# Performance work log

Measured on AMD Instinct MI355X. Metric: run time of the kernel, lower is better.

Reference implementation:

```python
"""Hybrid decoder block: pre-RMSNorm -> one combined input projection -> two parallel causal
token mixers (MoBA block-sparse attention, sliding-window GQA with attention sinks), both with
per-head QK RMS-norm and a shared T5 relative-position bias -> per-branch projection to D_MODEL,
per-channel sigmoid-gated merge -> one output projection -> residual; then pre-RMSNorm SwiGLU FFN
-> residual.

Inputs: x (BATCH, SEQ, D_MODEL) float32 plus per-layer weights (leading DEPTH axis) and one
relative-position bias table shared across layers (NUM_BUCKETS, A_HEADS + B_Q_HEADS).
Output: (BATCH, SEQ, D_MODEL).
"""
import math
import jax, jax.numpy as jnp
from jax import lax

D_MODEL = 2048
BATCH = 4
SEQ = 4096
DEPTH = 1

A_HEADS = 8
A_HEAD_DIM = 128
A_WIDTH = A_HEADS * A_HEAD_DIM
MOBA_BLOCK = 256
MOBA_TOPK = 3
MOBA_Q_CHUNK = 32
B_Q_HEADS = 16
B_KV_HEADS = 2
B_HEAD_DIM = 64
B_WIDTH = B_Q_HEADS * B_HEAD_DIM
B_KV_WIDTH = B_KV_HEADS * B_HEAD_DIM
WINDOW = 128
NUM_BUCKETS = 32
MAX_DISTANCE = 128
MAX_EXACT = NUM_BUCKETS // 2
N_BIAS_HEADS = A_HEADS + B_Q_HEADS
D_FF = -(-(8 * D_MODEL) // (3 * 256)) * 256
IN_SPLITS = [A_WIDTH, 2 * A_WIDTH, 3 * A_WIDTH,
             3 * A_WIDTH + B_WIDTH,
             3 * A_WIDTH + B_WIDTH + B_KV_WIDTH,
             3 * A_WIDTH + B_WIDTH + 2 * B_KV_WIDTH,
             3 * A_WIDTH + B_WIDTH + 2 * B_KV_WIDTH + D_MODEL]
IN_WIDTH = 3 * A_WIDTH + B_WIDTH + 2 * B_KV_WIDTH + 2 * D_MODEL
EPS = 1e-6
NEG = -1e30


def rmsnorm(x, g):
    xf = x.astype(jnp.float32)
    y = xf * lax.rsqrt(jnp.mean(xf * xf, axis=-1, keepdims=True) + EPS)
    return y.astype(x.dtype) * g.astype(x.dtype)


def t5_bucket(dist):
    """Unidirectional T5 bucket of distance q_pos - k_pos (int32, >= 0 where valid)."""
    n = jnp.maximum(dist, 0)
    nf = jnp.maximum(n, 1).astype(jnp.float32)
    large = MAX_EXACT + (jnp.log(nf / MAX_EXACT) / math.log(MAX_DISTANCE / MAX_EXACT)
                         * (NUM_BUCKETS - MAX_EXACT)).astype(jnp.int32)
    large = jnp.minimum(large, NUM_BUCKETS - 1)
    return jnp.where(n < MAX_EXACT, n, large)


def moba_attention(q, k, v, table_a):
    """q, k, v: (B, H, S, Dh). Each query attends to its own block (causal) plus the top
    min(3, #fully-past blocks) past blocks chosen by q . mean(k over block)."""
    B_, H, S, Dh = q.shape
    L = MOBA_BLOCK
    nb = -(-S // L)
    s_pad = nb * L
    pad = ((0, 0), (0, 0), (0, s_pad - S), (0, 0))
    kb = jnp.pad(k, pad).reshape(B_, H, nb, L, Dh)
    vb = jnp.pad(v, pad).reshape(B_, H, nb, L, Dh)
    kmean = jnp.mean(kb.astype(jnp.float32), axis=3)
    gate = jnp.einsum('bhsd,bhnd->bhsn', q.astype(jnp.float32), kmean)
    q_blk = jnp.arange(S) // L
    past = jnp.arange(nb)[None, :] < q_blk[:, None]
    gate = jnp.where(past, gate, NEG)
    k_sel = min(MOBA_TOPK, nb)
    _, sel = lax.top_k(gate, k_sel)
    sel_valid = sel < q_blk[:, None]

    C = MOBA_Q_CHUNK
    n_chunks = S // C
    q_ch = q.reshape(B_, H, n_chunks, C, Dh).transpose(2, 0, 1, 3, 4)
    sel_ch = sel.reshape(B_, H, n_chunks, C, k_sel).transpose(2, 0, 1, 3, 4)
    val_ch = sel_valid.reshape(B_, H, n_chunks, C, k_sel).transpose(2, 0, 1, 3, 4)
    b_ix = jnp.arange(B_)[:, None, None, None]
    h_ix = jnp.arange(H)[None, :, None, None]
    offs = jnp.arange(L)
    scale = Dh ** -0.5

    def chunk(args):
        c, qc, selc, validc = args
        q0 = c * C
        qpos = q0 + jnp.arange(C)
        own = q0 // L
        k_g = kb[b_ix, h_ix, selc]
        v_g = vb[b_ix, h_ix, selc]
        k_own = lax.dynamic_index_in_dim(kb, own, axis=2, keepdims=False)
        v_own = lax.dynamic_index_in_dim(vb, own, axis=2, keepdims=False)
        s_sel = jnp.einsum('bhcd,bhcnld->bhcnl', qc, k_g).reshape(B_, H, C, k_sel * L)
        s_own = jnp.einsum('bhcd,bhld->bhcl', qc, k_own)
        kpos_sel = (selc[..., None] * L + offs).reshape(B_, H, C, k_sel * L)
        dist_sel = qpos[None, None, :, None] - kpos_sel
        bias_sel = table_a[t5_bucket(dist_sel), h_ix].astype(jnp.float32)
        dist_own = qpos[:, None] - (own * L + offs)[None, :]
        bias_own = table_a[t5_bucket(dist_own)].transpose(2, 0, 1).astype(jnp.float32)
        mask_sel = jnp.broadcast_to(validc[..., None], (B_, H, C, k_sel, L)).reshape(B_, H, C, k_sel * L)
        mask_own = dist_own >= 0
        l_sel = jnp.where(mask_sel, s_sel.astype(jnp.float32) * scale + bias_sel, NEG)
        l_own = jnp.where(mask_own, s_own.astype(jnp.float32) * scale + bias_own, NEG)
        p = jax.nn.softmax(jnp.concatenate([l_sel, l_own], axis=-1), axis=-1).astype(v.dtype)
        p_sel = p[..., :k_sel * L].reshape(B_, H, C, k_sel, L)
        p_own = p[..., k_sel * L:]
        return (jnp.einsum('bhcnl,bhcnld->bhcd', p_sel, v_g)
                + jnp.einsum('bhcl,bhld->bhcd', p_own, v_own))

    out = lax.map(chunk, (jnp.arange(n_chunks), q_ch, sel_ch, val_ch))
    return out.transpose(1, 2, 0, 3, 4).reshape(B_, H, S, Dh)


def swa_sink_attention(q, k, v, sinks, table_b):
    """q: (B, Hq, S, Dh); k, v: (B, Hkv, S, Dh). Causal window of WINDOW keys (t-W, t],
    banded in WINDOW-sized query blocks, with a learned per-head sink logit in the softmax."""
    B_, Hq, S, Dh = q.shape
    Hkv = k.shape[1]
    G = Hq // Hkv
    W = WINDOW
    nq = S // W
    qb = q.reshape(B_, Hkv, G, nq, W, Dh)
    pad = ((0, 0), (0, 0), (W, 0), (0, 0))
    kp = jnp.pad(k, pad).reshape(B_, Hkv, nq + 1, W, Dh)
    vp = jnp.pad(v, pad).reshape(B_, Hkv, nq + 1, W, Dh)
    kband = jnp.concatenate([kp[:, :, :-1], kp[:, :, 1:]], axis=3)
    vband = jnp.concatenate([vp[:, :, :-1], vp[:, :, 1:]], axis=3)
    s = jnp.einsum('bkgnqd,bknld->bkgnql', qb, kband).astype(jnp.float32) * (Dh ** -0.5)
    qpos = jnp.arange(nq)[:, None] * W + jnp.arange(W)[None, :]
    kpos = jnp.arange(nq)[:, None] * W - W + jnp.arange(2 * W)[None, :]
    dist = qpos[:, :, None] - kpos[:, None, :]
    mask = (dist >= 0) & (dist < W) & (kpos[:, None, :] >= 0)
    bias = table_b[t5_bucket(dist)].astype(jnp.float32)
    bias = bias.transpose(3, 0, 1, 2).reshape(Hkv, G, nq, W, 2 * W)
    logits = jnp.where(mask, s + bias, NEG)
    sink = jnp.broadcast_to(sinks.astype(jnp.float32).reshape(1, Hkv, G, 1, 1, 1),
                            (B_, Hkv, G, nq, W, 1))
    p = jax.nn.softmax(jnp.concatenate([logits, sink], axis=-1), axis=-1)[..., :-1]
    out = jnp.einsum('bkgnql,bknld->bkgnqd', p.astype(v.dtype), vband)
    return out.reshape(B_, Hq, S, Dh)


def setup_inputs(seed: int = 0) -> dict:
    key = jax.random.key(seed)
    ks = jax.random.split(key, 16)

    def nrm(k, shape, scale):
        return jax.random.normal(k, shape, jnp.float32) * scale

    return {
        "x": nrm(ks[0], (BATCH, SEQ, D_MODEL), 1.0),
        "norm1_g": 1.0 + nrm(ks[1], (DEPTH, D_MODEL), 0.02),
        "w_in": nrm(ks[2], (DEPTH, D_MODEL, IN_WIDTH), D_MODEL ** -0.5),
        "q_norm_a": 1.0 + nrm(ks[3], (DEPTH, A_HEAD_DIM), 0.02),
        "k_norm_a": 1.0 + nrm(ks[4], (DEPTH, A_HEAD_DIM), 0.02),
        "q_norm_b": 1.0 + nrm(ks[5], (DEPTH, B_HEAD_DIM), 0.02),
        "k_norm_b": 1.0 + nrm(ks[6], (DEPTH, B_HEAD_DIM), 0.02),
        "rel_bias": nrm(ks[7], (NUM_BUCKETS, N_BIAS_HEADS), 0.5),
        "sinks": nrm(ks[8], (DEPTH, B_Q_HEADS), 0.5),
        "w_branch_a": nrm(ks[9], (DEPTH, A_WIDTH, D_MODEL), A_WIDTH ** -0.5),
        "w_branch_b": nrm(ks[10], (DEPTH, B_WIDTH, D_MODEL), B_WIDTH ** -0.5),
        "w_out": nrm(ks[11], (DEPTH, D_MODEL, D_MODEL), D_MODEL ** -0.5),
        "norm2_g": 1.0 + nrm(ks[12], (DEPTH, D_MODEL), 0.02),
        "w_gate_up": nrm(ks[13], (DEPTH, D_MODEL, 2 * D_FF), D_MODEL ** -0.5),
        "w_down": nrm(ks[14], (DEPTH, D_FF, D_MODEL), D_FF ** -0.5),
    }


def reference(x, norm1_g, w_in, q_norm_a, k_norm_a, q_norm_b, k_norm_b, rel_bias, sinks,
              w_branch_a, w_branch_b, w_out, norm2_g, w_gate_up, w_down):
    B_, S, _ = x.shape
    table_a = rel_bias[:, :A_HEADS]
    table_b = rel_bias[:, A_HEADS:]

    def heads(t, n, d):
        return t.reshape(B_, S, n, d).transpose(0, 2, 1, 3)

    for l in range(DEPTH):
        h = rmsnorm(x, norm1_g[l])
        proj = h @ w_in[l].astype(h.dtype)
        qa, ka, va, qb, kb, vb, ga, gb = jnp.split(proj, IN_SPLITS, axis=-1)
        qa = rmsnorm(heads(qa, A_HEADS, A_HEAD_DIM), q_norm_a[l])
        ka = rmsnorm(heads(ka, A_HEADS, A_HEAD_DIM), k_norm_a[l])
        va = heads(va, A_HEADS, A_HEAD_DIM)
        qb = rmsnorm(heads(qb, B_Q_HEADS, B_HEAD_DIM), q_norm_b[l])
        kb = rmsnorm(heads(kb, B_KV_HEADS, B_HEAD_DIM), k_norm_b[l])
        vb = heads(vb, B_KV_HEADS, B_HEAD_DIM)
        ya = moba_attention(qa, ka, va, table_a).transpose(0, 2, 1, 3).reshape(B_, S, A_WIDTH)
        yb = swa_sink_attention(qb, kb, vb, sinks[l], table_b).transpose(0, 2, 1, 3).reshape(B_, S, B_WIDTH)
        merged = (jax.nn.sigmoid(ga) * (ya @ w_branch_a[l].astype(ya.dtype))
                  + jax.nn.sigmoid(gb) * (yb @ w_branch_b[l].astype(yb.dtype)))
        x = x + merged @ w_out[l].astype(merged.dtype)
        h2 = rmsnorm(x, norm2_g[l])
        g, u = jnp.split(h2 @ w_gate_up[l].astype(h2.dtype), 2, axis=-1)
        x = x + (jax.nn.silu(g) * u) @ w_down[l].astype(h2.dtype)
    return x
```

## Files before the change

kernel.hip:

```cpp
#include <hip/hip_runtime.h>
#include <hip/hip_cooperative_groups.h>
#include <cstdio>
#include <cstdint>
namespace cg = cooperative_groups;

#ifndef DEFER_W
#define DEFER_W 1
#endif
#ifndef P4_FP8
#define P4_FP8 1
#endif
#ifndef MK_N_LAUNCHES
#define MK_N_LAUNCHES 1
#endif

constexpr int DM = 2048, BATCH = 4, SEQ = 4096, M = BATCH * SEQ;
constexpr int AH = 8, AD = 128, AW = 1024, LBLK = 256, NBLK = SEQ / LBLK;
constexpr int BHQ = 16, BKVH = 2, BD = 64, BW = 1024, BKW = 128, WIN = 128;
constexpr int DFF = 5632, INW = 8448, NBH = 24;
constexpr float EPS = 1e-6f, LOG2E = 1.4426950408889634f;
constexpr int TBLW = 132;

constexpr size_t MiB = 1u << 20;
constexpr size_t WS_CTL = 0, WS_TBL = 4096, WS_GNT = 24576  , WS_BAR = 32768, WS_KMEAN = 65536;
// ... 319 lines not shown
    const size_t tstep = 2 * hstep;
    const unsigned ldsw = (unsigned)wid * 1024u;
    const int aoff = lds_byte(wr * 64 + fr, fq * 8), boff = lds_byte(wc * 32 + fr, fq * 8);
#define PG8_SA(b, h) (((b) * 2 + (h)) * HTB)
#define PG8_SB(b, h) ((4 + (b) * 2 + (h)) * HTB)
#define PG8_STAGE(bufoff, gbase, voff) do { _Pragma("unroll") for (int _i = 0; _i < 2; ++_i) \
        __builtin_amdgcn_global_load_lds((const unsigned*)((const char*)(gbase) + (voff)[_i]), (PG8_LAS unsigned*)(lds + (bufoff) + ldsw + _i * 8192), 16, 0, 0); } while (0)
#define PG8_LDA(dst, b, h) do { _Pragma("unroll") for (int m = 0; m < 4; ++m) frag_ld(dst[m], lds + PG8_SA(b, h) + aoff + m * 2048); } while (0)
#define PG8_LDB(dst, b, h) do { _Pragma("unroll") for (int n = 0; n < 2; ++n) frag_ld(dst[n], lds + PG8_SB(b, h) + boff + n * 2048); } while (0)
#define PG8_MMA(ai, bj, At, Bt) do { __builtin_amdgcn_s_setprio(1); _Pragma("unroll") for (int m = 0; m < 4; ++m) _Pragma("unroll") for (int n = 0; n < 2; ++n) \
        acc[ai][bj][m][n] = frag_mma(Bt[n], At[m], acc[ai][bj][m][n]); __builtin_amdgcn_s_setprio(0); } while (0)
#define PG8_WAIT_V(n) asm volatile("s_waitcnt vmcnt(" #n ")" ::: "memory")
#define PG8_WAIT_L(n) asm volatile("s_waitcnt lgkmcnt(" #n ")" ::: "memory")
#define PG8_BAR __builtin_amdgcn_s_barrier()
#define PG8_SCHED __builtin_amdgcn_sched_barrier(0)
    Unit cur, nxt; int ui = 0;
    if (!S.next(0, cur)) return;
    f32x4 acc[2][2][4][2];
#pragma unroll
    for (int a = 0; a < 2; ++a)
#pragma unroll
        for (int b = 0; b < 2; ++b)
#pragma unroll
            for (int m = 0; m < 4; ++m)
#pragma unroll
                for (int n = 0; n < 2; ++n) acc[a][b][m][n] = (f32x4){0.f, 0.f, 0.f, 0.f};
    typedef typename FragSel<FP8>::T FragT;
    FragT At[4], B0[2], B1[2];
    const char* cA = (const char*)g.A + (size_t)cur.pm * tstep; const char* cB = (const char*)g.Bt + (size_t)cur.pn * tstep;
    PG8_STAGE(PG8_SB(0, 0), cB, voffB); PG8_STAGE(PG8_SB(0, 1), cB + hstep, voffB); PG8_STAGE(PG8_SA(0, 0), cA, voffA); PG8_STAGE(PG8_SA(0, 1), cA + hstep, voffA);
    if (wr == 1) PG8_BAR;
    PG8_WAIT_V(2); PG8_BAR;
    PG8_STAGE(PG8_SB(1, 0), cB + kstep, voffB); PG8_STAGE(PG8_SA(1, 0), cA + kstep, voffA); PG8_STAGE(PG8_SB(1, 1), cB + hstep + kstep, voffB);
    PG8_WAIT_V(6); PG8_BAR;
    for (;;) {
        const bool has_next = S.next(ui + 1, nxt);
        const char* nA = has_next ? (const char*)g.A + (size_t)nxt.pm * tstep : cA; const char* nB = has_next ? (const char*)g.Bt + (size_t)nxt.pn * tstep : cB;
        for (int t = 0; t < nt; t += 2) {
            const bool last = (t == nt - 2);
            const char* a1 = cA + (size_t)(t + 1) * kstep;
            const char* a2 = last ? nA : cA + (size_t)(t + 2) * kstep; const char* b2 = last ? nB : cB + (size_t)(t + 2) * kstep;
            const char* a3 = a2 + kstep; const char* b3 = b2 + kstep;
            if constexpr (Epi::HAS_MID) { if (t == Epi::MID_T) { if constexpr (FP8) mma_drain(); E.mid(acc, cur, wr, wc, fr, fq); } }
            PG8_LDB(B0, 0, 0); PG8_LDB(B1, 0, 1); PG8_SCHED; PG8_LDA(At, 0, 0); PG8_STAGE(PG8_SA(1, 1), a1 + hstep, voffA);
            PG8_WAIT_V(8); PG8_WAIT_L(0); PG8_BAR; PG8_MMA(0, 0, At, B0); PG8_MMA(0, 1, At, B1); PG8_BAR; PG8_SCHED;
            PG8_LDA(At, 0, 1); PG8_STAGE(PG8_SB(0, 0), b2, voffB); PG8_STAGE(PG8_SB(0, 1), b2 + hstep, voffB); PG8_STAGE(PG8_SA(0, 0), a2, voffA);
            PG8_WAIT_V(8); PG8_WAIT_L(0); PG8_BAR; PG8_MMA(1, 0, At, B0); PG8_MMA(1, 1, At, B1); PG8_BAR; PG8_SCHED;
            PG8_LDB(B0, 1, 0); PG8_LDB(B1, 1, 1); PG8_SCHED; PG8_LDA(At, 1, 0); PG8_STAGE(PG8_SA(0, 1), a2 + hstep, voffA);
            PG8_WAIT_V(8); PG8_WAIT_L(0); PG8_BAR; PG8_MMA(0, 0, At, B0); PG8_MMA(0, 1, At, B1); PG8_BAR; PG8_SCHED;
            PG8_LDA(At, 1, 1); PG8_STAGE(PG8_SB(1, 0), b3, voffB); PG8_STAGE(PG8_SB(1, 1), b3 + hstep, voffB); PG8_STAGE(PG8_SA(1, 0), a3, voffA);
            PG8_WAIT_V(8); PG8_WAIT_L(0); PG8_BAR; PG8_MMA(1, 0, At, B0); PG8_MMA(1, 1, At, B1); PG8_BAR; PG8_SCHED;
        }
        if constexpr (ALIGN_EPI) { if (wr == 0) PG8_BAR; }
        if constexpr (FP8) mma_drain();
        E(acc, cur, wr, wc, fr, fq);
        if constexpr (Epi::DUP_EPI) { asm volatile("" ::: "memory"); E(acc, cur, wr, wc, fr, fq); }
        if (!has_next) break;
#pragma unroll
        for (int a = 0; a < 2; ++a)
#pragma unroll
            for (int b = 0; b < 2; ++b)
#pragma unroll
                for (int m = 0; m < 4; ++m)
#pragma unroll
                    for (int n = 0; n < 2; ++n) acc[a][b][m][n] = (f32x4){0.f, 0.f, 0.f, 0.f};
        cur = nxt; cA = nA; cB = nB; ++ui;
        if constexpr (ALIGN_EPI) { if (wr == 1) PG8_BAR; }
    }
    PG8_WAIT_V(0);
    if constexpr (!ALIGN_EPI) { if (wr == 0) PG8_BAR; }
    PG8_BAR;
#undef PG8_SA
#undef PG8_SB
#undef PG8_STAGE
#undef PG8_LDA
#undef PG8_LDB
#undef PG8_MMA
#undef PG8_WAIT_V
#undef PG8_WAIT_L
#undef PG8_BAR
#undef PG8_SCHED
}
}

#define LAS __attribute__((address_space(3)))
typedef unsigned short bf16;
typedef short bf16x8 __attribute__((ext_vector_type(8)));
typedef short s16x4 __attribute__((ext_vector_type(4)));
typedef float f32x4 __attribute__((ext_vector_type(4)));
typedef float f32x16 __attribute__((ext_vector_type(16)));
typedef unsigned u32x4 __attribute__((ext_vector_type(4)));
typedef unsigned u32x2 __attribute__((ext_vector_type(2)));
constexpr int NWAVES = 8;
constexpr int RING_BYTES = 131072, LDS_BYTES = 147456;

struct Args {
    const float* in[15]; float* out; unsigned char* ws; int ph_lo, ph_hi, coop, pad;
};
struct Frame {
    LAS unsigned char* lds;
    int tid, lane, wave, vcu, G;
};
using pg8::cvt_pk_bf16; using pg8::bf_lo; using pg8::bf_hi;

__device__ __forceinline__ float wave_sum(float v) {
#pragma unroll
    for (int o = 1; o < 64; o <<= 1) v += __shfl_xor(v, o);
    return v;
}
__device__ __forceinline__ float wave_max(float v) {
#pragma unroll
    for (int o = 1; o < 64; o <<= 1) v = fmaxf(v, __shfl_xor(v, o));
    return v;
}
__device__ __forceinline__ int t5_bucket(int d) {
    if (d < 16) return d;
    const int thr[15] = {19, 21, 24, 27, 31, 35, 40, 46, 52, 59, 67, 77, 87, 99, 113};
    int b = 16;
#pragma unroll
    for (int k = 0; k < 15; ++k) b += (d >= thr[k]) ? 1 : 0;
    return b;
}

template <bool FP8W = false>
__device__ __forceinline__ void p0_transpose_item(const float* W, int ldw, int k0, int n0, bf16* WT, int ldt, int drow0, int koff, const float* kscale, LAS float* scr, int lane) {
    const int kr = lane >> 4, n4 = (lane & 15) * 4;
    f32x4 v[16];
#pragma unroll
    for (int i = 0; i < 16; ++i) v[i] = __builtin_nontemporal_load((const f32x4*)(W + (size_t)(k0 + 4 * i + kr) * ldw + n0 + n4));
    if (kscale) {
#pragma unroll
        for (int i = 0; i < 16; ++i) v[i] = v[i] * kscale[k0 + 4 * i + kr];
    }
#pragma unroll
    for (int i = 0; i < 16; ++i) { LAS float* d = scr + (4 * i + kr) * 65 + n4; d[0] = v[i][0]; d[1] = v[i][1]; d[2] = v[i][2]; d[3] = v[i][3]; }
    asm volatile("s_waitcnt lgkmcnt(0)" ::: "memory");
    const int c = lane & 7;
#pragma unroll
    for (int j = 0; j < 8; ++j) { const int n = (lane >> 3) + 8 * j; const LAS float* s = scr + (8 * c) * 65 + n;
        if constexpr (FP8W) {
            u32x2 o; o.x = pg8::pk4_fp8(s[0 * 65] * 32.f, s[1 * 65] * 32.f, s[2 * 65] * 32.f, s[3 * 65] * 32.f); o.y = pg8::pk4_fp8(s[4 * 65] * 32.f, s[5 * 65] * 32.f, s[6 * 65] * 32.f, s[7 * 65] * 32.f);
            *(u32x2*)((unsigned char*)WT + (size_t)(drow0 + n) * ldt + koff + k0 + 8 * c) = o;
        } else {
        u32x4 o; o.x = cvt_pk_bf16(s[0 * 65], s[1 * 65]); o.y = cvt_pk_bf16(s[2 * 65], s[3 * 65]); o.z = cvt_pk_bf16(s[4 * 65], s[5 * 65]); o.w = cvt_pk_bf16(s[6 * 65], s[7 * 65]);
        *(u32x4*)(WT + (size_t)(drow0 + n) * ldt + koff + k0 + 8 * c) = o; } }
    asm volatile("s_waitcnt lgkmcnt(0)" ::: "memory");
}
__device__ __forceinline__ void p0_weights(const Frame& F, const Args& a, int set, int gw, int NGW) {
    unsigned char* ws = a.ws;
    LAS float* scr = (LAS float*)(F.lds + F.wave * 16640);
    const float* w_in = a.in[2]; const float* w_a = a.in[9]; const float* w_b = a.in[10]; const float* w_out = a.in[11]; const float* g2 = a.in[12]; const float* w_gu = a.in[13]; const float* w_dn = a.in[14];
    constexpr int I_IN = (DM / 64) * (INW / 64), I_AB = (AW / 64) * (DM / 64), I_OUT = (DM / 64) * (DM / 64), I_GU = (DM / 64) * (2 * DFF / 64), I_DN = (DFF / 64) * (DM / 64);
    if (set == 0) {
        for (int it = gw; it < I_IN; it += NGW) {
            const int r = it, nb = INW / 64, kb = r / nb, n0 = (r % nb) * 64, gt = n0 >> 8, nin = n0 & 255;
            if (gt == 11 || gt >= 17) p0_transpose_item<true>(w_in, INW, kb * 64, n0, (bf16*)(ws + WS_WIN8), DM, (gt == 11 ? 0 : gt - 16) * 256 + nin, 0, nullptr, scr, F.lane);
            else p0_transpose_item(w_in, INW, kb * 64, n0, (bf16*)(ws + WS_WIN), DM, (gt < 11 ? gt : gt - 1) * 256 + nin, 0, nullptr, scr, F.lane);
        }
    } else {
        for (int it = gw; it < 2 * I_AB + I_OUT + I_DN + I_GU; it += NGW) {
            int r = it;
            if (r >= 2 * I_AB + I_OUT + I_DN) { r -= 2 * I_AB + I_OUT + I_DN; const int nb = 2 * DFF / 64, kb = r / nb, n0 = (r % nb) * 64;
              const int j = n0 < DFF ? n0 : n0 - DFF, drow = (j / 128) * 256 + (n0 < DFF ? 0 : 128) + (j % 128);
              p0_transpose_item(w_gu, 2 * DFF, kb * 64, n0, (bf16*)(ws + WS_WGU), DM, drow, 0, g2, scr, F.lane); continue; }
            if (r < I_AB) { const int nb = DM / 64, kb = r / nb, n0 = (r % nb) * 64; p0_transpose_item<(P4_FP8 != 0)>(w_a, DM, kb * 64, n0, (bf16*)(ws + WS_WAB), DM, n0, 0, nullptr, scr, F.lane); continue; } r -= I_AB;
            if (r < I_AB) { const int nb = DM / 64, kb = r / nb, n0 = (r % nb) * 64; p0_transpose_item<(P4_FP8 != 0)>(w_b, DM, kb * 64, n0, (bf16*)(ws + WS_WAB), DM, n0, AW, nullptr, scr, F.lane); continue; } r -= I_AB;
            if (r < I_OUT) { const int nb = DM / 64, kb = r / nb, n0 = (r % nb) * 64; p0_transpose_item<true>(w_out, DM, kb * 64, n0, (bf16*)(ws + WS_WOUT), DM, n0, 0, nullptr, scr, F.lane); continue; } r -= I_OUT;
            { const int nb = DM / 64, kb = r / nb, n0 = (r % nb) * 64; p0_transpose_item(w_dn, DM, kb * 64, n0, (bf16*)(ws + WS_WDN), DFF, n0, 0, nullptr, scr, F.lane); }
        }
    }
}
__device__ __forceinline__ void p0_prologue(const Frame& F_, const Args& a, int part) {
    Frame F = F_; F.lane = fresh_lane(); F.tid = F.wave * 64 + F.lane;
    unsigned char* ws = a.ws;
    const int gw = F.vcu * NWAVES + F.wave, NGW = F.G * NWAVES;
    if (part & 1) p0_weights(F, a, 0, gw, NGW);
    if (part & 4) p0_weights(F, a, 1, gw, NGW);
    const float* x = a.in[0]; const float* g1 = a.in[1]; bf16* XN = (bf16*)(ws + WS_RA); unsigned char* XN8 = (unsigned char*)a.out;
    f32x4 gv[8];
#pragma unroll
    for (int j = 0; j < 8; ++j) gv[j] = *((const f32x4*)g1 + F.lane + 64 * j);
    f32x4 vn[8];
    if (!(part & 2)) return;
    if (gw < M) {
#pragma unroll
        for (int j = 0; j < 8; ++j) vn[j] = __builtin_nontemporal_load((const f32x4*)(x + (size_t)gw * DM) + F.lane + 64 * j);
    }
    for (int m = gw; m < M; m += NGW) {
        f32x4 v[8]; float s = 0.f;
#pragma unroll
        for (int j = 0; j < 8; ++j) v[j] = vn[j];
        if (m + NGW < M) {
#pragma unroll
            for (int j = 0; j < 8; ++j) vn[j] = __builtin_nontemporal_load((const f32x4*)(x + (size_t)(m + NGW) * DM) + F.lane + 64 * j);
        }
#pragma unroll
        for (int j = 0; j < 8; ++j) s += (v[j][0] * v[j][0] + v[j][1] * v[j][1]) + (v[j][2] * v[j][2] + v[j][3] * v[j][3]);
        const float rs = __builtin_amdgcn_rsqf(wave_sum(s) * (1.f / DM) + EPS);
        u32x2* o8 = (u32x2*)(XN + (size_t)m * DM) + F.lane; unsigned* o4 = (unsigned*)(XN8 + (size_t)m * DM) + F.lane;
#pragma unroll
        for (int j = 0; j < 8; ++j) { const float y0 = v[j][0] * rs * gv[j][0], y1 = v[j][1] * rs * gv[j][1], y2 = v[j][2] * rs * gv[j][2], y3 = v[j][3] * rs * gv[j][3];
            u32x2 w; w.x = cvt_pk_bf16(y0, y1); w.y = cvt_pk_bf16(y2, y3); o8[64 * j] = w; o4[64 * j] = pg8::pk4_fp8(y0, y1, y2, y3); }
    }
    if (F.vcu == 0 && F.wave == 0) {
        const float* qna = a.in[3]; const float* kna = a.in[4]; const float* qnb = a.in[5]; const float* knb = a.in[6]; const float* rb = a.in[7]; const float* sinks = a.in[8];
        float* tbl = (float*)(ws + WS_TBL); const int l = F.lane;
        { float* gnt = (float*)(ws + WS_GNT); gnt[l] = qna[l]; gnt[64 + l] = qna[64 + l]; gnt[128 + l] = kna[l]; gnt[192 + l] = kna[64 + l]; gnt[256 + l] = qnb[l]; gnt[320 + l] = qnb[l]; gnt[384 + l] = knb[l]; gnt[448 + l] = knb[l]; }
        const float mqa = wave_max(fmaxf(fabsf(qna[l]), fabsf(qna[l + 64]))), mka = wave_max(fmaxf(fabsf(kna[l]), fabsf(kna[l + 64])));
        const float mqb = wave_max(fabsf(qnb[l])), mkb = wave_max(fabsf(knb[l]));
        for (int hh = 0; hh < NBH; ++hh) {
            const float mb = wave_max(rb[(l & 31) * NBH + hh]);
            float bl = (hh < AH ? 11.313708499f * mqa * mka : 8.f * mqb * mkb) + mb;
            if (hh >= AH) bl = fmaxf(bl, sinks[hh - AH]);
            const float BL2 = bl * LOG2E;
            for (int d = l; d <= 128; d += 64) tbl[hh * TBLW + d] = rb[t5_bucket(d) * NBH + hh] * LOG2E - BL2;
            if (l == 0) { tbl[hh * TBLW + 129] = -__builtin_inff(); tbl[hh * TBLW + 130] = hh >= AH ? __builtin_amdgcn_exp2f(sinks[hh - AH] * LOG2E - BL2) : 0.f; tbl[hh * TBLW + 131] = 0.f; }
        }
    }
}

__device__ __forceinline__ void p2_norm(const Frame& F_, const Args& a) {
    Frame F = F_; F.lane = fresh_lane(); F.tid = F.wave * 64 + F.lane;
    unsigned char* ws = a.ws;
    const int lane = F.lane, wave = F.wave;
    for (int u = F.vcu; u < 256; u += F.G) {
        const int type = u & 3, pm = u >> 2;
        if (type <= 2) {
            bf16* T = (bf16*)(ws + (type == 0 ? WS_QA : type == 1 ? WS_KA : WS_QB));
            const float* gn = a.in[type == 0 ? 3 : type == 1 ? 4 : 5];
            const int hd = type == 2 ? 64 : 128; const float qs = type == 0 ? 0.08838834764831845f * LOG2E : type == 2 ? 0.125f * LOG2E : 1.f;
            float gq[16];
#pragma unroll
            for (int j = 0; j < 16; ++j) gq[j] = gn[(lane * 16 + j) & (hd - 1)] * qs;
            float cs[16];
#pragma unroll
            for (int j = 0; j < 16; ++j) cs[j] = 0.f;
            for (int i = 0; i < 32; ++i) {
                bf16* p = T + (size_t)(pm * 256 + wave * 32 + i) * 1024 + lane * 16;
                const u32x4 w0 = *(const u32x4*)p, w1 = *(const u32x4*)(p + 8);
                float v[16];
#pragma unroll
                for (int j = 0; j < 4; ++j) { v[2 * j] = bf_lo(w0[j]); v[2 * j + 1] = bf_hi(w0[j]); v[8 + 2 * j] = bf_lo(w1[j]); v[9 + 2 * j] = bf_hi(w1[j]); }
                float ss = 0.f;
#pragma unroll
                for (int j = 0; j < 16; ++j) ss += v[j] * v[j];
                ss += __shfl_xor(ss, 1); ss += __shfl_xor(ss, 2); if (hd == 128) ss += __shfl_xor(ss, 4);
                const float rs = __builtin_amdgcn_rsqf(ss * (1.f / hd) + EPS);
#pragma unroll
                for (int j = 0; j < 16; ++j) { v[j] = v[j] * rs * gq[j]; cs[j] += v[j]; }
                u32x4 o0, o1;
#pragma unroll
                for (int j = 0; j < 4; ++j) { o0[j] = cvt_pk_bf16(v[2 * j], v[2 * j + 1]); o1[j] = cvt_pk_bf16(v[8 + 2 * j], v[9 + 2 * j]); }
                *(u32x4*)p = o0; *(u32x4*)(p + 8) = o1;
            }
            if (type == 1) {
                LAS float* red = (LAS float*)F.lds;
#pragma unroll
                for (int j = 0; j < 16; ++j) red[wave * 1024 + lane * 16 + j] = cs[j];
                __syncthreads();
                float* km = (float*)(ws + WS_KMEAN); const int b = pm / NBLK, n = pm % NBLK;
                for (int c = F.tid; c < 1024; c += 512) { float s = 0.f;
#pragma unroll
                    for (int w = 0; w < 8; ++w) s += red[w * 1024 + c];
                    km[(size_t)((b * AH + (c >> 7)) * NBLK + n) * AD + (c & 127)] = s * (1.f / LBLK); }
                __syncthreads();
            }
        } else {
            bf16* T = (bf16*)(ws + WS_KB); const float* gn = a.in[6];
            float gq[8];
#pragma unroll
            for (int j = 0; j < 8; ++j) gq[j] = gn[((lane & 7) * 8 + j)];
            for (int i = 0; i < 8; ++i) {
                bf16* p = T + (size_t)(pm * 256 + wave * 32 + i * 4 + (lane >> 4)) * 128 + (lane & 15) * 8;
                const u32x4 w0 = *(const u32x4*)p; float v[8];
#pragma unroll
                for (int j = 0; j < 4; ++j) { v[2 * j] = bf_lo(w0[j]); v[2 * j + 1] = bf_hi(w0[j]); }
                float ss = 0.f;
#pragma unroll
                for (int j = 0; j < 8; ++j) ss += v[j] * v[j];
                ss += __shfl_xor(ss, 1); ss += __shfl_xor(ss, 2); ss += __shfl_xor(ss, 4);
                const float rs = __builtin_amdgcn_rsqf(ss * (1.f / 64) + EPS);
                u32x4 o0;
#pragma unroll
                for (int j = 0; j < 4; ++j) o0[j] = cvt_pk_bf16(v[2 * j] * rs * gq[2 * j], v[2 * j + 1] * rs * gq[2 * j + 1]);
                *(u32x4*)p = o0;
            }
        }
    }
}

namespace att {
__device__ __forceinline__ int crow(int r, int hi) { return (r & 3) + 8 * (r >> 2) + 4 * hi; }
#define KSWZ(row, colB) ((row) * 256 + ((colB) ^ (((row) & 7) << 4)))
#define KSWZ64(row, colB) ((row) * 128 + ((colB) ^ (((row) & 7) << 4)))
__device__ __forceinline__ int v_off(int key, int d, int DB) { return ((key >> 3) * DB + (d >> 5)) * 512 + (key & 7) * 64 + (d & 31) * 2; }
typedef short v4i16_t __attribute__((ext_vector_type(4)));
__device__ __forceinline__ s16x4 vtr(const LAS unsigned char* p) { return __builtin_bit_cast(s16x4, __builtin_amdgcn_ds_read_tr16_b64_v4i16((LAS v4i16_t*)p)); }
__device__ __forceinline__ float swap_add(float v) { auto rr = __builtin_amdgcn_permlane32_swap(__float_as_uint(v), __float_as_uint(v), false, false); return __uint_as_float(rr[0]) + __uint_as_float(rr[1]); }
#define PK4(P, B_, OUT) do { unsigned a0 = cvt_pk_bf16(P[B_ + 0], P[B_ + 1]), a1 = cvt_pk_bf16(P[B_ + 2], P[B_ + 3]);                     \
        unsigned b0 = cvt_pk_bf16(P[B_ + 4], P[B_ + 5]), b1 = cvt_pk_bf16(P[B_ + 6], P[B_ + 7]);                                          \
        auto r0 = __builtin_amdgcn_permlane32_swap(a0, b0, false, false); auto r1 = __builtin_amdgcn_permlane32_swap(a1, b1, false, false); \
        u32x4 w = {r0[0], r1[0], r0[1], r1[1]}; OUT = __builtin_bit_cast(bf16x8, w); } while (0)

constexpr int A_V = 0, A_K = 32768, A_WS = 65536, A_TBL = 65536 + 2048, A_STG = 0;
constexpr int B_WS = 98304, B_TBL = 98304 + 2048, B_STG = 106496;

__device__ __forceinline__ void moba_unit(int tid, int b, int h, int qb, const bf16* QA, const bf16* KA, const bf16* VA, bf16* Y, const float* kmean, const float* tblg, LAS unsigned char* lds) {
    const int wid = __builtin_amdgcn_readfirstlane(tid >> 6), lane = tid & 63, r32 = lane & 31, hi = lane >> 5;
    LAS float* wsf = (LAS float*)(lds + A_WS) + wid * 64; LAS float* tbl = (LAS float*)(lds + A_TBL);
    const size_t rowbase = (size_t)b * SEQ;
    if (tid < TBLW) tbl[tid] = tblg[h * TBLW + tid];
    const bf16* Qw = QA + (rowbase + qb * LBLK + wid * 32 + r32) * AW + h * AD;
    bf16x8 qr[8];
#pragma unroll
    for (int d0 = 0; d0 < 8; ++d0) qr[d0] = *(const bf16x8*)(Qw + d0 * 16 + hi * 8);
    const bf16* Ksrc; const bf16* Vsrc;
    { const int krow = 8 * wid + (lane >> 4), kch = (lane & 15) ^ (krow & 7);
      const int vs = 4 * wid + (lane >> 5), vkey = (vs >> 2) * 8 + ((lane & 31) >> 2), vd = (vs & 3) * 32 + (lane & 3) * 8;
      Ksrc = KA + (rowbase + krow) * AW + h * AD + kch * 8; Vsrc = VA + (rowbase + vkey) * AW + h * AD + vd; }
    const int k1off = 4 * AW + ((((lane & 15) ^ ((8 * wid + (lane >> 4) + 4) & 7)) - ((lane & 15) ^ ((8 * wid + (lane >> 4)) & 7))) * 8);
#define DMA_TILE(t, bf) do { const size_t o_ = (size_t)(t) * 64 * AW; \
        __builtin_amdgcn_global_load_lds((const unsigned*)(Ksrc + o_), (LAS unsigned*)(lds + A_K + (bf) * 16384 + wid * 2048), 16, 0, 0); \
        __builtin_amdgcn_global_load_lds((const unsigned*)(Ksrc + o_ + k1off), (LAS unsigned*)(lds + A_K + (bf) * 16384 + wid * 2048 + 1024), 16, 0, 0); \
        __builtin_amdgcn_global_load_lds((const unsigned*)(Vsrc + o_), (LAS unsigned*)(lds + A_V + (bf) * 16384 + wid * 2048), 16, 0, 0); \
        __builtin_amdgcn_global_load_lds((const unsigned*)(Vsrc + o_ + 64), (LAS unsigned*)(lds + A_V + (bf) * 16384 + wid * 2048 + 1024), 16, 0, 0); } while (0)
    unsigned selmask = 0u;
    if (qb > 0) {
        float v0 = -__builtin_inff(), v1 = v0, v2 = v0; int i0 = -1, i1 = -1, i2 = -1;
        const float* kmb = kmean + (size_t)((b * AH + h) * NBLK) * AD + hi * 8;
        for (int n = 0; n < qb; ++n) {
            const float* km = kmb + n * AD; float s = 0.f;
#pragma unroll
            for (int d0 = 0; d0 < 8; ++d0) { const f32x4 ka = *(const f32x4*)(km + d0 * 16), kb = *(const f32x4*)(km + d0 * 16 + 4);
                const u32x4 qw = __builtin_bit_cast(u32x4, qr[d0]);
                s += bf_lo(qw[0]) * ka[0] + bf_hi(qw[0]) * ka[1] + bf_lo(qw[1]) * ka[2] + bf_hi(qw[1]) * ka[3] + bf_lo(qw[2]) * kb[0] + bf_hi(qw[2]) * kb[1] + bf_lo(qw[3]) * kb[2] + bf_hi(qw[3]) * kb[3]; }
            s = swap_add(s);
            if (s > v0) { v2 = v1; i2 = i1; v1 = v0; i1 = i0; v0 = s; i0 = n; }
            else if (s > v1) { v2 = v1; i2 = i1; v1 = s; i1 = n; }
            else if (s > v2) { v2 = s; i2 = n; }
        }
        selmask = (i0 >= 0 ? 1u << i0 : 0u) | (i1 >= 0 ? 1u << i1 : 0u) | (i2 >= 0 ? 1u << i2 : 0u);
    }
    DMA_TILE(0, 0);
    __syncthreads();
    const int NT = 4 * (qb + 1);
    const int qw0 = qb * LBLK + wid * 32;
    const float c128 = tbl[128];
    float l_reg = 0.f; f32x16 o[4];
#pragma unroll
    for (int d = 0; d < 4; ++d) o[d] = f32x16{};
    const int vrb = hi * 4 * 512 + ((lane & 15) >> 2) * 64 + ((lane >> 4) & 1) * 32 + (lane & 3) * 8;
    for (int t = 0; t < NT; ++t) {
        const int cur = t & 1;
        if (t + 1 < NT) DMA_TILE(t + 1, cur ^ 1);
        const int k0 = t * 64, n = t >> 2;
        const bool active = (k0 <= qw0 + 31);
        if (active) {
            f32x16 p0 = f32x16{}, p1 = f32x16{};
            {   const LAS unsigned char* Kb = lds + A_K + cur * 16384;
                const LAS unsigned char* kb[4];
#pragma unroll
                for (int dd = 0; dd < 4; ++dd) kb[dd] = Kb + KSWZ(r32, (dd * 16 + hi * 8) * 2);
#pragma unroll
                for (int d0 = 0; d0 < 8; ++d0) { const LAS unsigned char* ap = kb[d0 & 3] + (d0 >> 2) * 128;
                    const bf16x8 b0 = *(const LAS bf16x8*)ap, b1 = *(const LAS bf16x8*)(ap + 32 * 256);
                    p0 = __builtin_amdgcn_mfma_f32_32x32x16_bf16(b0, qr[d0], p0, 0, 0, 0);
                    p1 = __builtin_amdgcn_mfma_f32_32x32x16_bf16(b1, qr[d0], p1, 0, 0, 0);
                    if (d0 == 3) __builtin_amdgcn_sched_barrier(0); } }
            const bool sel = (n == qb) || ((selmask >> n) & 1u);
            const bool nearb = (qw0 - (k0 + 63) < 128);
            if (nearb) {
                int dq = qw0 + r32 - k0 - 4 * hi;
                asm volatile("" : "+v"(dq));
#pragma unroll
                for (int r = 0; r < 16; ++r) { const int c = (r & 3) + 8 * (r >> 2);
                    const int d0_ = dq - c, d1_ = dq - c - 32;
                    const int x0 = (d0_ < 0 || !sel) ? 129 : (d0_ > 128 ? 128 : d0_), x1 = (d1_ < 0 || !sel) ? 129 : (d1_ > 128 ? 128 : d1_);
                    p0[r] = __builtin_amdgcn_exp2f(p0[r] + tbl[x0]); p1[r] = __builtin_amdgcn_exp2f(p1[r] + tbl[x1]);
                    if ((r & 3) == 3) __builtin_amdgcn_sched_barrier(0); }
            } else {
                const float ca = sel ? c128 : -__builtin_inff();
#pragma unroll
                for (int r = 0; r < 16; ++r) { p0[r] = __builtin_amdgcn_exp2f(p0[r] + ca); p1[r] = __builtin_amdgcn_exp2f(p1[r] + ca); }
            }
            float ps = 0.f;
#pragma unroll
            for (int r = 0; r < 16; ++r) ps += p0[r];
#pragma unroll
            for (int r = 0; r < 16; ++r) ps += p1[r];
            l_reg += ps;
            bf16x8 pa0, pa1, pa2, pa3;
            PK4(p0, 0, pa0); PK4(p0, 8, pa1); PK4(p1, 0, pa2); PK4(p1, 8, pa3);
            const LAS unsigned char* Vb = lds + A_V + cur * 16384 + vrb;
#pragma unroll
            for (int d0 = 0; d0 < 4; ++d0) {
#define VFRAG(ks) ({ const s16x4 lo_ = vtr(Vb + (2 * (ks) * 4 + d0) * 512), hi_ = vtr(Vb + (2 * (ks) * 4 + d0) * 512 + 256); (bf16x8){lo_[0], lo_[1], lo_[2], lo_[3], hi_[0], hi_[1], hi_[2], hi_[3]}; })
                o[d0] = __builtin_amdgcn_mfma_f32_32x32x16_bf16(pa0, VFRAG(0), o[d0], 0, 0, 0);
                o[d0] = __builtin_amdgcn_mfma_f32_32x32x16_bf16(pa1, VFRAG(1), o[d0], 0, 0, 0);
                o[d0] = __builtin_amdgcn_mfma_f32_32x32x16_bf16(pa2, VFRAG(2), o[d0], 0, 0, 0);
                o[d0] = __builtin_amdgcn_mfma_f32_32x32x16_bf16(pa3, VFRAG(3), o[d0], 0, 0, 0);
#undef VFRAG
            }
        }
        __syncthreads();
    }
    l_reg = swap_add(l_reg);
    int lane_e = lane; asm volatile("" : "+v"(lane_e));
    const int r32e = lane_e & 31, hie = lane_e >> 5;
    if (hie == 0) wsf[r32e] = l_reg;
    asm volatile("s_waitcnt lgkmcnt(0)" ::: "memory");
#if P4_FP8
    LAS unsigned char* stg = lds + A_STG + wid * 4096;
    { LAS unsigned char* sp = stg + (4 * hie) * 128 + r32e; const LAS float* wl = wsf + 4 * hie;
#pragma unroll
    for (int r = 0; r < 16; ++r) { const int oc = (r & 3) + 8 * (r >> 2); const float rl = __builtin_amdgcn_rcpf(wl[oc]) * 16.f;
#pragma unroll
        for (int d0 = 0; d0 < 4; ++d0) sp[oc * 128 + d0 * 32] = (unsigned char)__builtin_amdgcn_cvt_pk_fp8_f32(o[d0][r] * rl, 0.f, 0, false); } }
    asm volatile("s_waitcnt lgkmcnt(0)" ::: "memory");
    unsigned char* Yw = (unsigned char*)Y + (rowbase + qb * LBLK + wid * 32) * DM + h * AD;
#pragma unroll
    for (int i = 0; i < 4; ++i) { const int row = i * 8 + (lane_e >> 3), ch = lane_e & 7; *(u32x4*)(Yw + (size_t)row * DM + ch * 16) = *(const LAS u32x4*)(stg + row * 128 + ch * 16); }
#else
    LAS bf16* stg = (LAS bf16*)(lds + A_STG + wid * 8192);
    { LAS bf16* sp = stg + (4 * hie) * 128 + r32e; const LAS float* wl = wsf + 4 * hie;
#pragma unroll
    for (int r = 0; r < 16; ++r) { const int oc = (r & 3) + 8 * (r >> 2); const float rl = __builtin_amdgcn_rcpf(wl[oc]);
#pragma unroll
        for (int d0 = 0; d0 < 4; ++d0) sp[oc * 128 + d0 * 32] = (bf16)(cvt_pk_bf16(o[d0][r] * rl, 0.f) & 0xffffu); } }
    asm volatile("s_waitcnt lgkmcnt(0)" ::: "memory");
    bf16* Yw = Y + (rowbase + qb * LBLK + wid * 32) * DM + h * AD;
#pragma unroll
    for (int i = 0; i < 8; ++i) { const int row = i * 4 + (lane_e >> 4), ch = lane_e & 15; *(u32x4*)(Yw + (size_t)row * DM + ch * 8) = *(const LAS u32x4*)(stg + row * 128 + ch * 8); }
#endif
    __syncthreads();
#undef DMA_TILE
}

__device__ __forceinline__ void swa_dma(int tid, int b, int kvh, int tq, const bf16* KB_, const bf16* VB_, LAS unsigned char* lds, int buf) {
    const int wid = __builtin_amdgcn_readfirstlane(tid >> 6), lane = tid & 63, t0 = tq * 64;
    const size_t rowbase = (size_t)b * SEQ;
#pragma unroll
    for (int i = 0; i < 3; ++i) { const int p = wid * 3 + i, key0 = t0 - 128 + 8 * p;
        if (key0 >= 0) {
            const int kr = lane >> 3, kch = (lane & 7) ^ ((8 * p + kr) & 7);
            __builtin_amdgcn_global_load_lds((const unsigned*)(KB_ + (rowbase + key0 + kr) * BKW + kvh * BD + kch * 8), (LAS unsigned*)(lds + buf * 49152 + p * 1024), 16, 0, 0);
            const int vk = (lane & 31) >> 2, vd = (lane >> 5) * 32 + (lane & 3) * 8;
            __builtin_amdgcn_global_load_lds((const unsigned*)(VB_ + (rowbase + key0 + vk) * BKW + kvh * BD + vd), (LAS unsigned*)(lds + buf * 49152 + 24576 + p * 1024), 16, 0, 0);
        } }
}
__device__ __forceinline__ void swa_compute(int tid, int b, int kvh, int tq, const bf16* QB_, bf16* Y, const float* tblg, LAS unsigned char* lds, int buf) {
    const int wid = __builtin_amdgcn_readfirstlane(tid >> 6), lane = tid & 63, r32 = lane & 31, hi = lane >> 5;
    const int hq = kvh * 8 + wid, t0 = tq * 64, c_lo = tq >= 2 ? 0 : 4 - 2 * tq;
    const size_t rowbase = (size_t)b * SEQ;
    LAS float* wsf = (LAS float*)(lds + B_WS) + wid * 64; LAS float* tbl = (LAS float*)(lds + B_TBL) + wid * TBLW;
    const LAS unsigned char* Kl = lds + buf * 49152; const LAS unsigned char* Vl = Kl + 24576;
    for (int i = lane; i < TBLW; i += 64) tbl[i] = tblg[(AH + hq) * TBLW + i];
    bf16x8 qr[2][4];
#pragma unroll
    for (int j = 0; j < 2; ++j)
#pragma unroll
        for (int d0 = 0; d0 < 4; ++d0) qr[j][d0] = *(const bf16x8*)(QB_ + (rowbase + t0 + 32 * j + r32) * BW + hq * BD + d0 * 16 + hi * 8);
    asm volatile("s_waitcnt lgkmcnt(0)" ::: "memory");
    const int vrb = hi * 2 * 512 + ((lane & 15) >> 2) * 64 + ((lane >> 4) & 1) * 32 + (lane & 3) * 8;
    const float sinkw = tbl[130];
#pragma unroll
    for (int j = 0; j < 2; ++j) {
        float l_reg = 0.f; f32x16 o[2]; o[0] = f32x16{}; o[1] = f32x16{};
#pragma unroll
        for (int cc = 0; cc < 5; ++cc) {
            const int c = cc + j;
            if (c >= c_lo) {
                f32x16 p0 = f32x16{};
#pragma unroll
                for (int d0 = 0; d0 < 4; ++d0) { const bf16x8 kf = *(const LAS bf16x8*)(Kl + KSWZ64(c * 32 + r32, (d0 * 16 + hi * 8) * 2));
                    p0 = __builtin_amdgcn_mfma_f32_32x32x16_bf16(kf, qr[j][d0], p0, 0, 0, 0); }
                int dq = 128 + r32 - 32 * cc - 4 * hi; float ps = 0.f;
                asm volatile("" : "+v"(dq));
#pragma unroll
                for (int r = 0; r < 16; ++r) { const int d_ = dq - ((r & 3) + 8 * (r >> 2)); const int x = (d_ < 0 || d_ >= WIN) ? 129 : d_;
                    p0[r] = __builtin_amdgcn_exp2f(p0[r] + tbl[x]); ps += p0[r]; }
                l_reg += ps;
                bf16x8 pa0, pa1; PK4(p0, 0, pa0); PK4(p0, 8, pa1);
                const LAS unsigned char* Vb = Vl + vrb + c * 4 * 1024;
#pragma unroll
                for (int d0 = 0; d0 < 2; ++d0) {
#define VFRAG(ks) ({ const s16x4 lo_ = vtr(Vb + (2 * (ks) * 2 + d0) * 512), hi_ = vtr(Vb + (2 * (ks) * 2 + d0) * 512 + 256); (bf16x8){lo_[0], lo_[1], lo_[2], lo_[3], hi_[0], hi_[1], hi_[2], hi_[3]}; })
                    o[d0] = __builtin_amdgcn_mfma_f32_32x32x16_bf16(pa0, VFRAG(0), o[d0], 0, 0, 0);
                    o[d0] = __builtin_amdgcn_mfma_f32_32x32x16_bf16(pa1, VFRAG(1), o[d0], 0, 0, 0);
#undef VFRAG
                }
            }
        }
        l_reg = swap_add(l_reg) + sinkw;
        if (hi == 0) wsf[r32] = l_reg;
// ... 228 lines not shown
```

Baseline: 1.692 ms.

## Compute MoBA block-gating scores with MFMA and rebalance weight-transpose work sets

Replaces the serial per-block scalar dot product and running top-3 insertion in MoBA gating with two bf16 MFMAs per d-chunk (a hi/lo split of the fp32 key means keeps precision). A permlane32 swap then gathers all 16 block scores per lane, followed by a branchless three-pass argmax over the masked scores. The gate/up weight transpose also moves from the second prologue set into the first, to balance work between the two weight-preparation phases. Risks are a different tie-breaking order in top-k selection and small rounding differences from the split-bf16 products.

Result: no change. 1.685 ms (-0.4%).

```diff
diff --git a/kernel.hip b/kernel.hip
--- a/kernel.hip
+++ b/kernel.hip
@@ -495,17 +495,20 @@
     const float* w_in = a.in[2]; const float* w_a = a.in[9]; const float* w_b = a.in[10]; const float* w_out = a.in[11]; const float* g2 = a.in[12]; const float* w_gu = a.in[13]; const float* w_dn = a.in[14];
     constexpr int I_IN = (DM / 64) * (INW / 64), I_AB = (AW / 64) * (DM / 64), I_OUT = (DM / 64) * (DM / 64), I_GU = (DM / 64) * (2 * DFF / 64), I_DN = (DFF / 64) * (DM / 64);
     if (set == 0) {
-        for (int it = gw; it < I_IN; it += NGW) {
-            const int r = it, nb = INW / 64, kb = r / nb, n0 = (r % nb) * 64, gt = n0 >> 8, nin = n0 & 255;
-            if (gt == 11 || gt >= 17) p0_transpose_item<true>(w_in, INW, kb * 64, n0, (bf16*)(ws + WS_WIN8), DM, (gt == 11 ? 0 : gt - 16) * 256 + nin, 0, nullptr, scr, F.lane);
-            else p0_transpose_item(w_in, INW, kb * 64, n0, (bf16*)(ws + WS_WIN), DM, (gt < 11 ? gt : gt - 1) * 256 + nin, 0, nullptr, scr, F.lane);
+        for (int it = gw; it < I_IN + I_GU; it += NGW) {
+            int r = it;
+            if (r < I_IN) { const int nb = INW / 64, kb = r / nb, n0 = (r % nb) * 64;
+                const int gt = n0 >> 8, nin = n0 & 255;
+                if (gt == 11 || gt >= 17) p0_transpose_item<true>(w_in, INW, kb * 64, n0, (bf16*)(ws + WS_WIN8), DM, (gt == 11 ? 0 : gt - 16) * 256 + nin, 0, nullptr, scr, F.lane);
+                else p0_transpose_item(w_in, INW, kb * 64, n0, (bf16*)(ws + WS_WIN), DM, (gt < 11 ? gt : gt - 1) * 256 + nin, 0, nullptr, scr, F.lane);
+                continue; } r -= I_IN;
+            { const int nb = 2 * DFF / 64, kb = r / nb, n0 = (r % nb) * 64;
+              const int j = n0 < DFF ? n0 : n0 - DFF, drow = (j / 128) * 256 + (n0 < DFF ? 0 : 128) + (j % 128);
+              p0_transpose_item(w_gu, 2 * DFF, kb * 64, n0, (bf16*)(ws + WS_WGU), DM, drow, 0, g2, scr, F.lane); }
         }
     } else {
-        for (int it = gw; it < 2 * I_AB + I_OUT + I_DN + I_GU; it += NGW) {
+        for (int it = gw; it < 2 * I_AB + I_OUT + I_DN; it += NGW) {
             int r = it;
-            if (r >= 2 * I_AB + I_OUT + I_DN) { r -= 2 * I_AB + I_OUT + I_DN; const int nb = 2 * DFF / 64, kb = r / nb, n0 = (r % nb) * 64;
-              const int j = n0 < DFF ? n0 : n0 - DFF, drow = (j / 128) * 256 + (n0 < DFF ? 0 : 128) + (j % 128);
-              p0_transpose_item(w_gu, 2 * DFF, kb * 64, n0, (bf16*)(ws + WS_WGU), DM, drow, 0, g2, scr, F.lane); continue; }
             if (r < I_AB) { const int nb = DM / 64, kb = r / nb, n0 = (r % nb) * 64; p0_transpose_item<(P4_FP8 != 0)>(w_a, DM, kb * 64, n0, (bf16*)(ws + WS_WAB), DM, n0, 0, nullptr, scr, F.lane); continue; } r -= I_AB;
             if (r < I_AB) { const int nb = DM / 64, kb = r / nb, n0 = (r % nb) * 64; p0_transpose_item<(P4_FP8 != 0)>(w_b, DM, kb * 64, n0, (bf16*)(ws + WS_WAB), DM, n0, AW, nullptr, scr, F.lane); continue; } r -= I_AB;
             if (r < I_OUT) { const int nb = DM / 64, kb = r / nb, n0 = (r % nb) * 64; p0_transpose_item<true>(w_out, DM, kb * 64, n0, (bf16*)(ws + WS_WOUT), DM, n0, 0, nullptr, scr, F.lane); continue; } r -= I_OUT;
@@ -669,20 +672,35 @@
         __builtin_amdgcn_global_load_lds((const unsigned*)(Vsrc + o_ + 64), (LAS unsigned*)(lds + A_V + (bf) * 16384 + wid * 2048 + 1024), 16, 0, 0); } while (0)
     unsigned selmask = 0u;
     if (qb > 0) {
-        float v0 = -__builtin_inff(), v1 = v0, v2 = v0; int i0 = -1, i1 = -1, i2 = -1;
-        const float* kmb = kmean + (size_t)((b * AH + h) * NBLK) * AD + hi * 8;
-        for (int n = 0; n < qb; ++n) {
-            const float* km = kmb + n * AD; float s = 0.f;
-#pragma unroll
-            for (int d0 = 0; d0 < 8; ++d0) { const f32x4 ka = *(const f32x4*)(km + d0 * 16), kb = *(const f32x4*)(km + d0 * 16 + 4);
-                const u32x4 qw = __builtin_bit_cast(u32x4, qr[d0]);
-                s += bf_lo(qw[0]) * ka[0] + bf_hi(qw[0]) * ka[1] + bf_lo(qw[1]) * ka[2] + bf_hi(qw[1]) * ka[3] + bf_lo(qw[2]) * kb[0] + bf_hi(qw[2]) * kb[1] + bf_lo(qw[3]) * kb[2] + bf_hi(qw[3]) * kb[3]; }
-            s = swap_add(s);
-            if (s > v0) { v2 = v1; i2 = i1; v1 = v0; i1 = i0; v0 = s; i0 = n; }
-            else if (s > v1) { v2 = v1; i2 = i1; v1 = s; i1 = n; }
-            else if (s > v2) { v2 = s; i2 = n; }
-        }
-        selmask = (i0 >= 0 ? 1u << i0 : 0u) | (i1 >= 0 ? 1u << i1 : 0u) | (i2 >= 0 ? 1u << i2 : 0u);
+        f32x16 g = f32x16{};
+        const float* kmr = kmean + (size_t)((b * AH + h) * NBLK + (r32 & 15)) * AD + hi * 8;
+#pragma unroll
+        for (int d0 = 0; d0 < 8; ++d0) {
+            const f32x4 ka = *(const f32x4*)(kmr + d0 * 16), kb = *(const f32x4*)(kmr + d0 * 16 + 4);
+            u32x4 hw, lw;
+            hw.x = cvt_pk_bf16(ka[0], ka[1]); hw.y = cvt_pk_bf16(ka[2], ka[3]); hw.z = cvt_pk_bf16(kb[0], kb[1]); hw.w = cvt_pk_bf16(kb[2], kb[3]);
+            lw.x = cvt_pk_bf16(ka[0] - bf_lo(hw.x), ka[1] - bf_hi(hw.x)); lw.y = cvt_pk_bf16(ka[2] - bf_lo(hw.y), ka[3] - bf_hi(hw.y));
+            lw.z = cvt_pk_bf16(kb[0] - bf_lo(hw.z), kb[1] - bf_hi(hw.z)); lw.w = cvt_pk_bf16(kb[2] - bf_lo(hw.w), kb[3] - bf_hi(hw.w));
+            g = __builtin_amdgcn_mfma_f32_32x32x16_bf16(__builtin_bit_cast(bf16x8, hw), qr[d0], g, 0, 0, 0);
+            g = __builtin_amdgcn_mfma_f32_32x32x16_bf16(__builtin_bit_cast(bf16x8, lw), qr[d0], g, 0, 0, 0);
+        }
+        float G[16];
+#pragma unroll
+        for (int r = 0; r < 8; ++r) {
+            auto rr = __builtin_amdgcn_permlane32_swap(__float_as_uint(g[r]), __float_as_uint(g[r]), false, false);
+            const float other = hi ? __uint_as_float(rr[0]) : __uint_as_float(rr[1]);
+            const int nlo = (r & 3) + 8 * (r >> 2);
+            G[nlo] = hi ? other : g[r]; G[nlo + 4] = hi ? g[r] : other;
+        }
+#pragma unroll
+        for (int n = 0; n < 16; ++n) G[n] = (n < qb) ? G[n] : -__builtin_inff();
+#pragma unroll
+        for (int pass = 0; pass < 3; ++pass) {
+            float best = -__builtin_inff(); int bi = 16;
+#pragma unroll
+            for (int n = 0; n < 16; ++n) { const bool c = !((selmask >> n) & 1u) && (G[n] > best); best = c ? G[n] : best; bi = c ? n : bi; }
+            selmask |= (bi < 16) ? (1u << bi) : 0u;
+        }
     }
     DMA_TILE(0, 0);
     __syncthreads();
```
